# Performance work log

Hardware: AMD Instinct MI355X
Metric: run time of the kernel (lower is better)

## Reference

```python
"""Hybrid bidirectional encoder trunk: DEPTH interleaved residual layers.

Layer i uses token mixer (i mod 3): 0 = dilated sliding-window attention
(LongNet mixture of dilations), 1 = short gated convolution (LFM2 style),
2 = grouped-query attention with 2-D axial rotary (Flux style). Every layer
is followed by a dense squared-ReLU MLP. Pre-RMSNorm before every sub-layer.

Input  x: (BATCH, SEQ, D_MODEL) float32
Output  : (BATCH, SEQ, D_MODEL)
"""
import jax, jax.numpy as jnp
from jax import lax

D_MODEL = 1024
BATCH = 4
SEQ = 8192
DEPTH = 4

N_MIXERS = 3
HEAD_DIM = 64
EPS = 1e-6
NEG_INF = -1e30

A_HEADS = D_MODEL // HEAD_DIM
A_WINDOWS = (128, 512, 2048)
A_DILATIONS = (1, 4, 16)
A_GROUPS = len(A_WINDOWS)
ROPE_THETA = 500000.0
ROPE_DIMS = HEAD_DIM // 4

B_CONV_WIDTH = 3

C_Q_HEADS = D_MODEL // HEAD_DIM
C_KV_HEADS = 4
C_THETA = 10000.0
Q_BLOCK = 128
GRID_W = 64

D_FF = 4 * D_MODEL

N_A = len(range(0, DEPTH, N_MIXERS))
N_B = len(range(1, DEPTH, N_MIXERS))
N_C = len(range(2, DEPTH, N_MIXERS))


def rms_norm(x, g):
    xf = x.astype(jnp.float32)
    y = xf * lax.rsqrt(jnp.mean(xf * xf, axis=-1, keepdims=True) + EPS)
    return (y * g.astype(jnp.float32)).astype(x.dtype)


def rope_angles(pos, dim, theta):
    inv = theta ** (-jnp.arange(0, dim, 2, dtype=jnp.float32) / dim)
    ang = pos.astype(jnp.float32)[:, None] * inv[None, :]
    return jnp.cos(ang), jnp.sin(ang)


def apply_rope(x, cos, sin):
    half = x.shape[-1] // 2
    xf = x.astype(jnp.float32)
    x1, x2 = xf[..., :half], xf[..., half:]
    c, s = cos[:, None, :], sin[:, None, :]
    return jnp.concatenate([x1 * c - x2 * s, x2 * c + x1 * s], axis=-1).astype(x.dtype)


def partial_rope(x, cos, sin):
    return jnp.concatenate([apply_rope(x[..., :ROPE_DIMS], cos, sin), x[..., ROPE_DIMS:]], axis=-1)


def dilated_group(q, k, v, dilation, radius):
    """Bidirectional dilated window attention for one (window, dilation) group.

    Query t attends to keys t + dilation * j, j in [-radius, radius]. Keys are
    gathered by stride: the sequence is split into `dilation` residue streams
    (t = m * dilation + r), inside which the pattern is a plain band of radius
    `radius`, evaluated in banded blocks of `radius` queries x 3*radius keys.
    q, k, v: (B, S, H, Dh). Returns unnormalised numerator (B,S,H,Dh) f32,
    softmax denominator (B,S,H) f32 and row max (B,S,H) f32.
    """
    B, S, H, Dh = q.shape
    L = S // dilation
    nb = -(-L // radius)
    Lp = nb * radius

    def split(t):
        t = jnp.moveaxis(t.reshape(B, L, dilation, H, Dh), 2, 1)
        return jnp.pad(t, ((0, 0), (0, 0), (0, Lp - L), (0, 0), (0, 0)))

    def band(t):
        tp = jnp.pad(t, ((0, 0), (0, 0), (radius, radius), (0, 0), (0, 0)))
        tb = tp.reshape(B, dilation, nb + 2, radius, H, Dh)
        return jnp.concatenate([tb[:, :, :-2], tb[:, :, 1:-1], tb[:, :, 2:]], axis=3)

    qb = split(q).reshape(B, dilation, nb, radius, H, Dh)
    kb = band(split(k))
    vb = band(split(v))

    q_idx = jnp.arange(Lp).reshape(nb, radius)
    k_idx = jnp.arange(nb)[:, None] * radius - radius + jnp.arange(3 * radius)[None, :]
    mask = ((jnp.abs(q_idx[:, :, None] - k_idx[:, None, :]) <= radius)
            & (k_idx[:, None, :] >= 0) & (k_idx[:, None, :] < L))

    s = jnp.einsum('bdnqhe,bdnkhe->bdnqhk', qb, kb).astype(jnp.float32) * (HEAD_DIM ** -0.5)
    s = jnp.where(mask[None, None, :, :, None, :], s, NEG_INF)
    mx = jnp.max(s, axis=-1)
    p = jnp.exp(s - mx[..., None])
    den = jnp.sum(p, axis=-1)
    num = jnp.einsum('bdnqhk,bdnkhe->bdnqhe', p, vb.astype(jnp.float32))

    def unsplit(t):
        rest = t.shape[4:]
        t = t.reshape((B, dilation, Lp) + rest)[:, :, :L]
        return jnp.moveaxis(t, 1, 2).reshape((B, S) + rest)

    return unsplit(num), unsplit(den), unsplit(mx)


def mixer_a(h, w_qkv, q_gain, k_gain, w_o, cos, sin):
    B, S, _ = h.shape
    qkv = (h @ w_qkv).reshape(B, S, A_GROUPS, 3, A_HEADS, HEAD_DIM)
    nums, dens, mxs = [], [], []
    for g in range(A_GROUPS):
        dil = A_DILATIONS[g]
        radius = A_WINDOWS[g] // (2 * dil)
        q = partial_rope(rms_norm(qkv[:, :, g, 0], q_gain[g]), cos, sin)
        k = partial_rope(rms_norm(qkv[:, :, g, 1], k_gain[g]), cos, sin)
        v = qkv[:, :, g, 2]
        num, den, mx = dilated_group(q, k, v, dil, radius)
        nums.append(num); dens.append(den); mxs.append(mx)
    mx = jnp.stack(mxs, 0)
    wts = jnp.exp(mx - jnp.max(mx, axis=0, keepdims=True))
    num = jnp.sum(wts[..., None] * jnp.stack(nums, 0), axis=0)
    den = jnp.sum(wts * jnp.stack(dens, 0), axis=0)
    o = (num / den[..., None]).astype(h.dtype).reshape(B, S, D_MODEL)
    return o @ w_o


def mixer_b(h, w_in, conv_w, w_out):
    b_gate, c_gate, xt = jnp.split(h @ w_in, 3, axis=-1)
    u = c_gate * xt
    y = lax.conv_general_dilated(u, conv_w[:, None, :].astype(u.dtype), window_strides=(1,),
                                 padding=((1, 1),), dimension_numbers=('NWC', 'WIO', 'NWC'),
                                 feature_group_count=D_MODEL)
    return (b_gate * y) @ w_out


def axial_rope(x, cos_r, sin_r, cos_c, sin_c):
    half = HEAD_DIM // 2
    return jnp.concatenate([apply_rope(x[..., :half], cos_r, sin_r),
                            apply_rope(x[..., half:], cos_c, sin_c)], axis=-1)


def mixer_c(h, w_qkv, q_gain, k_gain, w_o):
    B, S, _ = h.shape
    rows = S // GRID_W
    row_id = jnp.repeat(jnp.arange(rows), GRID_W)
    col_id = jnp.tile(jnp.arange(GRID_W), rows)
    cos_r, sin_r = rope_angles(row_id, HEAD_DIM // 2, C_THETA)
    cos_c, sin_c = rope_angles(col_id, HEAD_DIM // 2, C_THETA)

    qkv = h @ w_qkv
    nq, nk = C_Q_HEADS * HEAD_DIM, C_KV_HEADS * HEAD_DIM
    q = qkv[..., :nq].reshape(B, S, C_Q_HEADS, HEAD_DIM)
    k = qkv[..., nq:nq + nk].reshape(B, S, C_KV_HEADS, HEAD_DIM)
    v = qkv[..., nq + nk:].reshape(B, S, C_KV_HEADS, HEAD_DIM)
    q = axial_rope(rms_norm(q, q_gain), cos_r, sin_r, cos_c, sin_c)
    k = axial_rope(rms_norm(k, k_gain), cos_r, sin_r, cos_c, sin_c)

    grp = C_Q_HEADS // C_KV_HEADS
    nblk = S // Q_BLOCK
    qb = jnp.moveaxis(q.reshape(B, nblk, Q_BLOCK, C_KV_HEADS, grp, HEAD_DIM), 1, 0)

    def attend(qblk):
        s = jnp.einsum('bqhgd,bkhd->bhgqk', qblk, k).astype(jnp.float32) * (HEAD_DIM ** -0.5)
        p = jax.nn.softmax(s, axis=-1)
        return jnp.einsum('bhgqk,bkhd->bqhgd', p.astype(v.dtype), v)

    o = lax.map(attend, qb)
    o = jnp.moveaxis(o, 0, 1).reshape(B, S, D_MODEL)
    return o @ w_o


def mlp_sq_relu(h, w1, w2):
    return jnp.square(jax.nn.relu(h @ w1)) @ w2


def setup_inputs(seed: int = 0) -> dict:
    key = jax.random.key(seed)
    ks = jax.random.split(key, 20)
    D, Dh = D_MODEL, HEAD_DIM
    nrm = lambda k, shape, fan_in: jax.random.normal(k, shape, jnp.float32) * (fan_in ** -0.5)
    gain = lambda k, shape: 1.0 + 0.02 * jax.random.normal(k, shape, jnp.float32)
    c_cols = (C_Q_HEADS + 2 * C_KV_HEADS) * Dh
    return {
        "x": jax.random.normal(ks[0], (BATCH, SEQ, D), jnp.float32),
        "norm1": gain(ks[1], (DEPTH, D)),
        "norm2": gain(ks[2], (DEPTH, D)),
        "a_wqkv": nrm(ks[3], (N_A, D, A_GROUPS * 3 * D), D),
        "a_q_gain": gain(ks[4], (N_A, A_GROUPS, Dh)),
        "a_k_gain": gain(ks[5], (N_A, A_GROUPS, Dh)),
        "a_wo": nrm(ks[6], (N_A, D, D), D),
        "b_win": nrm(ks[7], (N_B, D, 3 * D), D),
        "b_conv": nrm(ks[8], (N_B, B_CONV_WIDTH, D), B_CONV_WIDTH),
        "b_wout": nrm(ks[9], (N_B, D, D), D),
        "c_wqkv": nrm(ks[10], (N_C, D, c_cols), D),
        "c_q_gain": gain(ks[11], (N_C, Dh)),
        "c_k_gain": gain(ks[12], (N_C, Dh)),
        "c_wo": nrm(ks[13], (N_C, D, D), D),
        "mlp_w1": nrm(ks[14], (DEPTH, D, D_FF), D),
        "mlp_w2": nrm(ks[15], (DEPTH, D_FF, D), D_FF),
    }


def reference(x, norm1, norm2, a_wqkv, a_q_gain, a_k_gain, a_wo, b_win, b_conv, b_wout,
              c_wqkv, c_q_gain, c_k_gain, c_wo, mlp_w1, mlp_w2):
    S = x.shape[1]
    cos, sin = rope_angles(jnp.arange(S), ROPE_DIMS, ROPE_THETA)
    h = x
    for i in range(DEPTH):
        kind, j = i % N_MIXERS, i // N_MIXERS
        y = rms_norm(h, norm1[i])
        if kind == 0:
            y = mixer_a(y, a_wqkv[j], a_q_gain[j], a_k_gain[j], a_wo[j], cos, sin)
        elif kind == 1:
            y = mixer_b(y, b_win[j], b_conv[j], b_wout[j])
        else:
            y = mixer_c(y, c_wqkv[j], c_q_gain[j], c_k_gain[j], c_wo[j])
        h = h + y
        h = h + mlp_sq_relu(rms_norm(h, norm2[i]), mlp_w1[i], mlp_w2[i])
    return h
```

## Files before the change

kernel.hip:

```cpp
#include <hip/hip_runtime.h>
#include <hip/hip_cooperative_groups.h>
#include <hip/hip_bf16.h>
#include <cstdio>
#include <cstdint>
#include <cmath>
namespace cg = cooperative_groups;
namespace pg8 {
#define PG8_LAS __attribute__((address_space(3)))
typedef unsigned short bf16_t;
typedef short bf16x8 __attribute__((ext_vector_type(8)));
typedef float f32x4 __attribute__((ext_vector_type(4)));
typedef unsigned u32x4 __attribute__((ext_vector_type(4)));
constexpr int BM = 256, BK = 64, HALF = 128, HTB = HALF * BK * 2  , STAGE_BYTES = 8 * HTB, NXCD = 8, WGM = 8;

__host__ __device__ __forceinline__ int lds_byte(int r, int c) { const int st = (r >> 4) * 2 + (c >> 5), rr = r & 15, cc = c & 31, ob = rr * 64 + cc * 2; return st * 1024 + (ob ^ (((ob >> 9) & 1) << 5)); }
__host__ __device__ __forceinline__ void stage_rc(int b, int& R, int& C) { const int st = b / 1024, sb = b % 1024, swz = sb ^ (((sb >> 9) & 1) << 5); R = (st >> 1) * 16 + swz / 64; C = (st & 1) * 32 + (swz % 64) / 2; }
__host__ __device__ __forceinline__ int perm32(int rho) { const int n = rho >> 4, i = rho & 15; return 8 * (i >> 2) + 4 * n + (i & 3); }

struct Unit { int pm, pn; };
struct Gemm { const bf16_t* A; const bf16_t* Bt; int M, N, K; };

struct StaticOrder {
    int nM, nN, nwg, G, c;
    __host__ __device__ void init(int M, int N, int G_, int c_) { nM = M / BM; nN = N / BM; nwg = nM * nN; G = G_; c = c_; }
    __host__ __device__ bool next(int i, Unit& u) const {
        const long L = (long)i * G + c; if (L >= nwg) return false;
        int wgid = (int)L; { const int q = nwg / NXCD, r = nwg % NXCD, xcd = wgid % NXCD, off = wgid / NXCD; wgid = (xcd < r ? xcd * (q + 1) : r * (q + 1) + (xcd - r) * q) + off; }
        const int nig = WGM * nN, gid = wgid / nig, fm = gid * WGM, gsz = (nM - fm) < WGM ? (nM - fm) : WGM;
        u.pm = fm + ((wgid % nig) % gsz); u.pn = (wgid % nig) / gsz; return true;
    }
    __device__ __forceinline__ void a_ready(const Unit&) const {}
    __device__ __forceinline__ void done(const Unit&) const {}
};
typedef unsigned u32x2 __attribute__((ext_vector_type(2)));
typedef float f32x2e_t __attribute__((ext_vector_type(2))); typedef __bf16 bf16x2e_t __attribute__((ext_vector_type(2)));
__device__ __forceinline__ unsigned cvt_pk_bf16(float lo, float hi) { f32x2e_t v = {lo, hi}; bf16x2e_t b = __builtin_convertvector(v, bf16x2e_t); return __builtin_bit_cast(unsigned, b); }
template <int ACT  > struct EpiStore {
    static constexpr bool PERM = true, AFTER_DRAIN = false, HEADMAP = false;
    bf16_t* O; int ldc; const float* ssq;
    __device__ __forceinline__ void operator()(const f32x4 (&acc)[2][2][4][2], const Unit& u, int wr, int wc, int fr, int fq) const {
        asm volatile("" : "+v"(fr));
        const int row0 = u.pm * BM + wr * 64 + fr; const int col0 = u.pn * BM + wc * 32 + 8 * fq;
        float rstd[2][4];
#pragma unroll
        for (int ai = 0; ai < 2; ++ai)
#pragma unroll
            for (int m = 0; m < 4; ++m) rstd[ai][m] = ssq[row0 + ai * HALF + m * 16];
#pragma unroll
        for (int ai = 0; ai < 2; ++ai)
#pragma unroll
            for (int m = 0; m < 4; ++m) rstd[ai][m] = __builtin_amdgcn_rsqf(rstd[ai][m] * (1.0f / 1024.0f) + 1e-6f);
#pragma unroll
        for (int ai = 0; ai < 2; ++ai)
#pragma unroll
            for (int m = 0; m < 4; ++m) { bf16_t* rowp = O + (size_t)(row0 + ai * HALF + m * 16) * ldc + col0;
#pragma unroll
                for (int bj = 0; bj < 2; ++bj) { f32x4 v0 = acc[ai][bj][m][0] * rstd[ai][m], v1 = acc[ai][bj][m][1] * rstd[ai][m];
                    if (ACT == 1) {
#pragma unroll
                        for (int e = 0; e < 4; ++e) { const float a = fmaxf(v0[e], 0.f), b = fmaxf(v1[e], 0.f); v0[e] = a * a; v1[e] = b * b; } }
                    u32x4 w; w.x = cvt_pk_bf16(v0[0], v0[1]); w.y = cvt_pk_bf16(v0[2], v0[3]); w.z = cvt_pk_bf16(v1[0], v1[1]); w.w = cvt_pk_bf16(v1[2], v1[3]);
                    *(u32x4*)(rowp + bj * HALF) = w; } }
    }
};
template <bool NORM> struct EpiResid {
    static constexpr bool PERM = false, AFTER_DRAIN = false, HEADMAP = false;
    const float* base; float* out; int ldc; bf16_t* Yb; float* ssq;
    __device__ __forceinline__ void operator()(const f32x4 (&acc)[2][2][4][2], const Unit& u, int wr, int wc, int fr, int fq) const {
        asm volatile("" : "+v"(fr), "+v"(fq));
        const int col0 = u.pn * BM + wc * 32 + 4 * fq;
#pragma unroll
        for (int ab = 0; ab < 4; ++ab) { const int ai = ab >> 1, mb = (ab & 1) * 2;
            f32x4 bs[2][2][2];
#pragma unroll
            for (int mm = 0; mm < 2; ++mm) { const int m = mb + mm; const size_t off = (size_t)(u.pm * BM + ai * HALF + wr * 64 + m * 16 + fr) * ldc + col0;
#pragma unroll
                for (int bj = 0; bj < 2; ++bj)
#pragma unroll
                    for (int n = 0; n < 2; ++n) bs[mm][bj][n] = *(const f32x4*)(base + off + bj * HALF + n * 16); }
#pragma unroll
            for (int mm = 0; mm < 2; ++mm) { const int m = mb + mm; const int r = ai * HALF + wr * 64 + m * 16 + fr; const size_t off = (size_t)(u.pm * BM + r) * ldc + col0; float ssum = 0.f;
#pragma unroll
                for (int bj = 0; bj < 2; ++bj)
#pragma unroll
                    for (int n = 0; n < 2; ++n) { const f32x4 o = bs[mm][bj][n] + acc[ai][bj][m][n]; *(f32x4*)(out + off + bj * HALF + n * 16) = o;
                        if (NORM) { u32x2 w; w.x = cvt_pk_bf16(o[0], o[1]); w.y = cvt_pk_bf16(o[2], o[3]); *(u32x2*)(Yb + off + bj * HALF + n * 16) = w; ssum += (o[0] * o[0] + o[1] * o[1]) + (o[2] * o[2] + o[3] * o[3]); } }
                if (NORM) { ssum += __shfl_xor(ssum, 16); ssum += __shfl_xor(ssum, 32); if (fq == 0) atomicAdd(ssq + u.pm * BM + r, ssum); } }
            asm volatile("" ::: "memory");
        }
    }
};

template <int MODE> struct EpiQK {
    static constexpr bool PERM = true, AFTER_DRAIN = false, HEADMAP = true;
    bf16_t* O; int ldc; const float* ssq; const float* qg; const float* kg; const float* tcos; const float* tsin; float qscale;
    __device__ __forceinline__ void operator()(const f32x4 (&acc)[2][2][4][2], const Unit& u, int wr, int wc, int fr, int fq) const {
        asm volatile("" : "+v"(fr), "+v"(fq));
        const int kind = (MODE == 1) ? (u.pn >> 2) : (u.pn < 4 ? 0 : u.pn - 3);
        const int row0 = u.pm * BM + wr * 64 + fr; const int col0 = u.pn * BM + 64 * wc + 8 * fq;
        float sc[2][4];
#pragma unroll
        for (int ai = 0; ai < 2; ++ai)
#pragma unroll
            for (int m = 0; m < 4; ++m) sc[ai][m] = ssq[row0 + ai * HALF + m * 16];
#pragma unroll
        for (int ai = 0; ai < 2; ++ai)
#pragma unroll
            for (int m = 0; m < 4; ++m) sc[ai][m] = __builtin_amdgcn_rsqf(sc[ai][m] * (1.0f / 1024.0f) + 1e-6f);
        if (kind == 2) {
#pragma unroll
            for (int ai = 0; ai < 2; ++ai)
#pragma unroll
                for (int m = 0; m < 4; ++m) { const int row = row0 + ai * HALF + m * 16; bf16_t* rowp = O + (size_t)row * ldc + col0;
#pragma unroll
                    for (int bj = 0; bj < 2; ++bj) { const f32x4 v0 = acc[ai][bj][m][0] * sc[ai][m], v1 = acc[ai][bj][m][1] * sc[ai][m];
                        u32x4 w; w.x = cvt_pk_bf16(v0[0], v0[1]); w.y = cvt_pk_bf16(v0[2], v0[3]); w.z = cvt_pk_bf16(v1[0], v1[1]); w.w = cvt_pk_bf16(v1[2], v1[3]);
                        *(u32x4*)(rowp + bj * 32) = w; } }
            return;
        }
        const float* g = (kind == 0) ? qg : kg; const float qs = (kind == 0) ? qscale : 1.f;
        f32x4 gv[2][2];
#pragma unroll
        for (int bj = 0; bj < 2; ++bj)
#pragma unroll
            for (int n = 0; n < 2; ++n) gv[bj][n] = *(const f32x4*)(g + 32 * bj + 8 * fq + 4 * n) * qs;
        float ss[2][4];
#pragma unroll
        for (int ai = 0; ai < 2; ++ai)
#pragma unroll
            for (int m = 0; m < 4; ++m) { float s2 = 0.f;
#pragma unroll
                for (int bj = 0; bj < 2; ++bj)
#pragma unroll
                    for (int n = 0; n < 2; ++n) { const f32x4 a = acc[ai][bj][m][n]; s2 += (a[0] * a[0] + a[1] * a[1]) + (a[2] * a[2] + a[3] * a[3]); }
                ss[ai][m] = s2; }
#pragma unroll
        for (int ai = 0; ai < 2; ++ai)
#pragma unroll
            for (int m = 0; m < 4; ++m) ss[ai][m] += __shfl_xor(ss[ai][m], 16);
#pragma unroll
        for (int ai = 0; ai < 2; ++ai)
#pragma unroll
            for (int m = 0; m < 4; ++m) ss[ai][m] += __shfl_xor(ss[ai][m], 32);
#pragma unroll
        for (int ai = 0; ai < 2; ++ai)
#pragma unroll
            for (int m = 0; m < 4; ++m) { const float r1 = sc[ai][m]; sc[ai][m] = r1 * __builtin_amdgcn_rsqf(ss[ai][m] * (r1 * r1) * (1.0f / 64.0f) + 1e-6f); }
        const float sgn = (MODE == 1) ? ((fq & 1) ? 1.f : -1.f) : ((fq & 2) ? 1.f : -1.f);
        constexpr int RB = 1;
#pragma unroll
        for (int ab = 0; ab < 8 / RB; ++ab) { const int ai = (ab * RB) >> 2, mb = (ab * RB) & 3;
            f32x4 cv[RB][(MODE == 1) ? 2 : 4], sv[RB][(MODE == 1) ? 2 : 4];
#pragma unroll
            for (int mm = 0; mm < RB; ++mm) { const int m = mb + mm; const int s = (row0 + ai * HALF + m * 16) & 8191;
                if (MODE == 1) {
#pragma unroll
                    for (int n = 0; n < 2; ++n) { if (fq < 2) { cv[mm][n] = *(const f32x4*)(tcos + s * 8 + 4 * n); sv[mm][n] = *(const f32x4*)(tsin + s * 8 + 4 * n) * sgn; } else { cv[mm][n] = (f32x4){1.f, 1.f, 1.f, 1.f}; sv[mm][n] = (f32x4){0.f, 0.f, 0.f, 0.f}; } }
                } else {
#pragma unroll
                    for (int bj = 0; bj < 2; ++bj) { const int pos = (bj == 0) ? (s >> 6) : (s & 63);
#pragma unroll
// ... 337 lines not shown
  #undef PKW
  #undef PAF
  #undef VFR
  #undef PIN
  #undef MX3
  #undef GAPA
  #undef GAPB
  #undef EX
  #undef VRD
  #undef KRD
  #undef STEP
  #undef ENDW
  {auto rr=__builtin_amdgcn_permlane32_swap(__float_as_uint(l_reg),__float_as_uint(l_reg),false,false);l_reg=__uint_as_float(rr[0])+__uint_as_float(rr[1]);}
  if(hi==0)wsf[32+r32]=l_reg;asm volatile("s_waitcnt lgkmcnt(0)":::"memory");
  float rli[16];
  #pragma unroll
  for(int r=0;r<16;++r)rli[r]=__builtin_amdgcn_rcpf(wsf[32+crow(r,hi)]);
  bf16*Ow=O+(rowbase+q0+wid*QBLK)*OP;
  { bf16*stg=(bf16*)(shm+LDS_OST)+wid*2048;
    #pragma unroll
    for(int r=0;r<16;++r){const int orow=crow(r,hi);
      #pragma unroll
      for(int d0=0;d0<2;++d0)stg[orow*64+d0*32+r32]=__float2bfloat16(o[d0][r]*rli[r]);}
    asm volatile("s_waitcnt lgkmcnt(0)":::"memory");
    #pragma unroll
    for(int i=0;i<4;++i){const int row=i*8+(lane>>3),ch=lane&7; const u32x4 v=*(const u32x4*)(stg+row*64+ch*8); ATTN_STORE16(Ow+(long)row*OP+ch*8,v);} }
  asm volatile("s_waitcnt lgkmcnt(0)\n\ts_barrier":::"memory");
  #undef DMA_K
  #undef DMA_V
  #undef CMASK
  #undef START
  #undef RESC
  #undef ROT
}
constexpr int ATTN_LDS_BYTES=LDS_BYTES;
#undef SBAR
#undef WAIT_BAR
}
#define LAS __attribute__((address_space(3)))
typedef unsigned short bf16;
typedef unsigned v4u __attribute__((ext_vector_type(4)));
typedef float f32x4 __attribute__((ext_vector_type(4)));
typedef float f32x16 __attribute__((ext_vector_type(16)));
typedef short bf16x8 __attribute__((ext_vector_type(8)));
typedef short s16x4 __attribute__((ext_vector_type(4)));
#define LDS_WAIT() asm volatile("s_waitcnt lgkmcnt(0)" ::: "memory")

constexpr int NWAVES = 8, NTHR = 512;
constexpr int M_TOK = 32768, SEQ = 8192, DMODEL = 1024, DFF = 4096;
constexpr int LDS_BYTES = 147456;
constexpr float RMS_EPS = 1e-6f;
constexpr float C2 = 0.125f * 1.4426950408889634f;
constexpr size_t MiB = 1u << 20;
constexpr size_t WS_SSQ = 0;
constexpr size_t WS_TAB = 1 * MiB;
constexpr size_t WS_LSE = 2 * MiB;
constexpr size_t WS_W = 4 * MiB;
constexpr size_t WS_Y = 122 * MiB;
constexpr size_t WS_O = 186 * MiB;
constexpr size_t WS_BIG = 250 * MiB;
constexpr size_t WS_END = 506 * MiB;
constexpr size_t WO_AQKV = 0, WO_AWO = 18874368, WO_BIN = 20971520, WO_BOUT = 24117248, WO_CQKV = 25165824, WO_CWO = 26738688, WO_W1 = 27787264, WO_W2 = 44564480, WO_END = 61341696;
static_assert(WS_W + WO_END * 2 <= WS_Y, "weights fit");
constexpr int TAB_ACOS = 0, TAB_ASIN = 65536, TAB_CCOS = 131072, TAB_CSIN = 131072 + 2048;

__device__ __forceinline__ unsigned f2bf(float f) { unsigned u = __builtin_bit_cast(unsigned, f); return (u + 0x7fffu + ((u >> 16) & 1u)) >> 16; }
__device__ __forceinline__ unsigned pk2(float lo, float hi) { return f2bf(lo) | (f2bf(hi) << 16); }
__device__ __forceinline__ float bflo(unsigned w) { return __builtin_bit_cast(float, w << 16); }
__device__ __forceinline__ float bfhi(unsigned w) { return __builtin_bit_cast(float, w & 0xffff0000u); }
__device__ __forceinline__ float wave_sum(float v) {
#pragma unroll
    for (int o = 1; o < 64; o <<= 1) v += __shfl_xor(v, o);
    return v;
}

__device__ __forceinline__ void tr_item(const float* W, const float* gain, int K, int N, bf16* WT, LAS float* scr, int item, int lane) {
    const int nblk = N / 32, kb = item / nblk, nb = item % nblk, k0 = 64 * kb, n0 = 32 * nb;
    float wv[32];
#pragma unroll
    for (int i = 0; i < 32; ++i) { const int kk = 2 * i + (lane >> 5); wv[i] = W[(size_t)(k0 + kk) * N + n0 + (lane & 31)]; }
    if (gain) {
#pragma unroll
        for (int i = 0; i < 32; ++i) wv[i] *= gain[k0 + 2 * i + (lane >> 5)];
    }
#pragma unroll
    for (int i = 0; i < 32; ++i) scr[(2 * i + (lane >> 5)) * 33 + (lane & 31)] = wv[i];
    LDS_WAIT(); asm volatile("" ::: "memory");
    const int c = lane & 7;
#pragma unroll
    for (int j = 0; j < 4; ++j) { const int n = (lane >> 3) + 8 * j; const LAS float* s = scr + (8 * c) * 33 + n;
        v4u o; o.x = pk2(s[0 * 33], s[1 * 33]); o.y = pk2(s[2 * 33], s[3 * 33]); o.z = pk2(s[4 * 33], s[5 * 33]); o.w = pk2(s[6 * 33], s[7 * 33]);
        *(v4u*)(WT + (size_t)(n0 + n) * K + k0 + 8 * c) = o; }
    LDS_WAIT(); asm volatile("" ::: "memory");
}
__device__ __forceinline__ void sincos_tab(double x, float& c, float& s) {
    const double n = rint(x * 0.15915494309189533577);
    double r = fma(-n, 6.283185307179586232, x); r = fma(-n, 2.449293598294706414e-16, r);
    const double r2 = r * r;
    double ts = r, ss = r, tc = 1.0, sc = 1.0;
#pragma unroll
    for (int k = 1; k <= 14; ++k) { ts *= r2 * (-1.0 / (double)((2 * k) * (2 * k + 1))); ss += ts; tc *= r2 * (-1.0 / (double)((2 * k - 1) * (2 * k))); sc += tc; }
    c = (float)sc; s = (float)ss;
}
__device__ __forceinline__ void norm_row(const float* xrow, bf16* orow, int lane) {
    const f32x4* xr = (const f32x4*)xrow + lane;
    f32x4 v[4]; float s = 0.f;
#pragma unroll
    for (int j = 0; j < 4; ++j) { v[j] = xr[64 * j]; s += (v[j].x * v[j].x + v[j].y * v[j].y) + (v[j].z * v[j].z + v[j].w * v[j].w); }
    const float rstd = 1.f / sqrtf(wave_sum(s) * (1.f / DMODEL) + RMS_EPS);
    unsigned long long* o8 = (unsigned long long*)orow + lane;
#pragma unroll
    for (int j = 0; j < 4; ++j) o8[64 * j] = (unsigned long long)pk2(v[j].x * rstd, v[j].y * rstd) | ((unsigned long long)pk2(v[j].z * rstd, v[j].w * rstd) << 32);
}
__device__ __forceinline__ void xprep_phase(const float* src, bf16* dst, float* ssq, int gw, int NGW, int lane) {
    for (int m = gw; m < M_TOK; m += NGW) {
        const f32x4* xr = (const f32x4*)(src + (size_t)m * DMODEL) + lane; f32x4 v[4]; float s = 0.f;
#pragma unroll
        for (int j = 0; j < 4; ++j) { v[j] = xr[64 * j]; s += (v[j].x * v[j].x + v[j].y * v[j].y) + (v[j].z * v[j].z + v[j].w * v[j].w); }
        s = wave_sum(s); if (lane == 0) ssq[m] = s;
        unsigned long long* o8 = (unsigned long long*)(dst + (size_t)m * DMODEL) + lane;
#pragma unroll
        for (int j = 0; j < 4; ++j) o8[64 * j] = (unsigned long long)pk2(v[j].x, v[j].y) | ((unsigned long long)pk2(v[j].z, v[j].w) << 32);
    }
}

template <int KIND> __device__ __forceinline__ void qknorm_phase(bf16* buf, const float* qg, const float* kg, const float* tab, int gtid, int NTH) {
    constexpr int NSLOT = KIND == 0 ? 32 : 20, PITCH = KIND == 0 ? 3072 : 1536;
    const int total = M_TOK * NSLOT * 2;
    for (int idx = gtid; idx < total; idx += NTH) {
        const int half = idx & 1, hr = idx >> 1, hs = hr % NSLOT, row = hr / NSLOT;
        bf16* p = buf + (size_t)row * PITCH + hs * 64 + half * 32;
        v4u w[4];
#pragma unroll
        for (int j = 0; j < 4; ++j) w[j] = *(const v4u*)(p + 8 * j);
        float x[32];
#pragma unroll
        for (int j = 0; j < 4; ++j) { x[8 * j + 0] = bflo(w[j].x); x[8 * j + 1] = bfhi(w[j].x); x[8 * j + 2] = bflo(w[j].y); x[8 * j + 3] = bfhi(w[j].y);
                                      x[8 * j + 4] = bflo(w[j].z); x[8 * j + 5] = bfhi(w[j].z); x[8 * j + 6] = bflo(w[j].w); x[8 * j + 7] = bfhi(w[j].w); }
        float ss = 0.f;
#pragma unroll
        for (int i = 0; i < 32; ++i) ss += x[i] * x[i];
        ss += __shfl_xor(ss, 1);
        const float rs = 1.f / sqrtf(ss * (1.f / 64.f) + RMS_EPS);
        const bool isq = hs < 16;
        const float* g = (isq ? qg : kg) + half * 32;
#pragma unroll
        for (int j = 0; j < 8; ++j) { const f32x4 gv = *(const f32x4*)(g + 4 * j); x[4 * j] *= rs * gv.x; x[4 * j + 1] *= rs * gv.y; x[4 * j + 2] *= rs * gv.z; x[4 * j + 3] *= rs * gv.w; }
        const int s = row & (SEQ - 1);
        if (KIND == 0) {
            if (half == 0) {
                const float* ct = tab + TAB_ACOS + s * 8; const float* st = tab + TAB_ASIN + s * 8;
#pragma unroll
                for (int j = 0; j < 2; ++j) { const f32x4 cv = *(const f32x4*)(ct + 4 * j), sv = *(const f32x4*)(st + 4 * j);
#pragma unroll
                    for (int e = 0; e < 4; ++e) { const int i = 4 * j + e; const float a = x[i], b = x[i + 8]; x[i] = a * cv[e] - b * sv[e]; x[i + 8] = b * cv[e] + a * sv[e]; } }
            }
        } else {
            const int pos = half == 0 ? (s >> 6) : (s & 63);
            const float* ct = tab + TAB_CCOS + pos * 16; const float* st = tab + TAB_CSIN + pos * 16;
#pragma unroll
            for (int j = 0; j < 4; ++j) { const f32x4 cv = *(const f32x4*)(ct + 4 * j), sv = *(const f32x4*)(st + 4 * j);
#pragma unroll
                for (int e = 0; e < 4; ++e) { const int i = 4 * j + e; const float a = x[i], b = x[i + 16]; x[i] = a * cv[e] - b * sv[e]; x[i + 16] = b * cv[e] + a * sv[e]; } }
        }
        const float qs = isq ? C2 : 1.f;
#pragma unroll
        for (int j = 0; j < 4; ++j) { v4u o; o.x = pk2(x[8 * j] * qs, x[8 * j + 1] * qs); o.y = pk2(x[8 * j + 2] * qs, x[8 * j + 3] * qs); o.z = pk2(x[8 * j + 4] * qs, x[8 * j + 5] * qs); o.w = pk2(x[8 * j + 6] * qs, x[8 * j + 7] * qs);
            *(v4u*)(p + 8 * j) = o; }
    }
}

__device__ __forceinline__ void convgate_phase(const bf16* in, const float* cw, bf16* out, int gtid, int NTH) {
// ... 177 lines not shown
    nloc = mine > 0u ? mine : 1u; nx = cnt > 0u ? cnt : 1u;
}

__device__ __forceinline__ void xcd_barrier(const XcdBarrier& b) {
    asm volatile("s_waitcnt vmcnt(0)" ::: "memory");
    __syncthreads();
    if (threadIdx.x == 0) {
        unsigned* bar = b.bar;
        __builtin_amdgcn_s_waitcnt(0);
        unsigned nloc = b.st[0], nx = b.st[1];
        if (nloc == 0u) { xcd_barrier_complete(bar, b.x, nloc, nx); b.st[0] = nloc; b.st[1] = nx; }
        const unsigned old = xb_add(&bar[XB_XSUB(b.x)], 1u);
        const unsigned gen = old / nloc;
        if (old + 1u == (gen + 1u) * nloc) {
            __builtin_amdgcn_fence(__ATOMIC_RELEASE, "agent");
            asm volatile("s_waitcnt vmcnt(0)" ::: "memory");
            const unsigned og = xb_add(&bar[XB_TOP], 1u);
            const unsigned tg = og / nx;
            if (og + 1u == (tg + 1u) * nx) xb_add(&bar[XB_TOPGEN], 1u);
            else XB_SPIN(xb_ld(&bar[XB_TOPGEN]) == tg, bar);
            __builtin_amdgcn_fence(__ATOMIC_ACQUIRE, "agent");
            xb_add(&bar[XB_XGEN(b.x)], 1u);
            asm volatile("s_waitcnt vmcnt(0)" ::: "memory");
        } else {
            XB_SPIN(xb_ld(&bar[XB_XGEN(b.x)]) == gen, bar);
            __builtin_amdgcn_fence(__ATOMIC_ACQUIRE, "agent");
            asm volatile("s_waitcnt vmcnt(0)" ::: "memory");
        }
    }
    __syncthreads();
}

struct Args { const float* in[16]; float* out; unsigned char* ws; double baseA, baseC; };
enum { I_X = 0, I_N1, I_N2, I_AWQKV, I_AQG, I_AKG, I_AWO, I_BWIN, I_BCONV, I_BWOUT, I_CWQKV, I_CQG, I_CKG, I_CWO, I_W1, I_W2 };

#ifndef RES_ALIGN
#define RES_ALIGN true
#endif
typedef __attribute__((address_space(4))) const unsigned char* kargp_t;
__device__ __forceinline__ const float* arg_in(int i) { kargp_t ka = (kargp_t)__builtin_amdgcn_kernarg_segment_ptr(); asm volatile("" : "+s"(ka)); return *(const float* __attribute__((address_space(4))) const*)(ka + 8 * i); }
__device__ __forceinline__ float* arg_out() { kargp_t ka = (kargp_t)__builtin_amdgcn_kernarg_segment_ptr(); asm volatile("" : "+s"(ka)); return *(float* __attribute__((address_space(4))) const*)(ka + 128); }
__device__ __forceinline__ unsigned char* arg_ws() { kargp_t ka = (kargp_t)__builtin_amdgcn_kernarg_segment_ptr(); asm volatile("" : "+s"(ka)); return *(unsigned char* __attribute__((address_space(4))) const*)(ka + 136); }
__device__ __forceinline__ double arg_base(int i) { kargp_t ka = (kargp_t)__builtin_amdgcn_kernarg_segment_ptr(); asm volatile("" : "+s"(ka)); return *(const double __attribute__((address_space(4)))*)(ka + 144 + 8 * i); }
#define PH_IDS() int tid = threadIdx.x; asm volatile("" : "+v"(tid)); const int lane = tid & 63; const int wave = __builtin_amdgcn_readfirstlane(tid >> 6); \
    int G = gridDim.x, bx = blockIdx.x; asm volatile("" : "+s"(G), "+s"(bx)); \
    const int gw = bx * NWAVES + wave, NGW = G * NWAVES, gtid = bx * NTHR + tid, NTH = G * NTHR; (void)lane; (void)gw; (void)NGW; (void)gtid; (void)NTH; \
    unsigned char* ws = arg_ws(); (void)ws
#define WT_ ((bf16*)(ws + WS_W))
#define Y_ ((bf16*)(ws + WS_Y))
#define OB_ ((bf16*)(ws + WS_O))
#define BIG_ ((bf16*)(ws + WS_BIG))
#define TAB_ ((float*)(ws + WS_TAB))
#define LSE_ ((float*)(ws + WS_LSE))
#define SSQ_(i) ((float*)(ws + WS_SSQ) + (size_t)(i) * M_TOK)

constexpr size_t WS_BAR = WS_TAB + 768 * 1024;
constexpr int MISC_OFF = LDS_BYTES - 64;
#define XSYNC_() do { XcdBarrier b_; b_.bar = (unsigned*)(arg_ws() + WS_BAR); b_.x = xb_xcc_id(); b_.st = (volatile LAS unsigned*)(ldsp + MISC_OFF); xcd_barrier(b_); } while (0)
#ifdef PROBE_DUP_SYNC
#define GSYNC() do { XSYNC_(); XSYNC_(); } while (0)
#else
#define GSYNC() XSYNC_()
#endif
__global__ void __launch_bounds__(NTHR, 2) fwd_megakernel(Args args) {
    extern __shared__ __attribute__((aligned(16))) unsigned char lds[];
    cg::grid_group grid = cg::this_grid();
    LAS unsigned char* ldsp = (LAS unsigned char*)lds;
    (void)args;
    if (threadIdx.x < 16) ((LAS unsigned*)(ldsp + MISC_OFF))[threadIdx.x] = 0u;
    __syncthreads();

#ifdef PROBE_DUP_P0
    for (int rep_ = 0; rep_ < 2; ++rep_)
#endif
    {
        PH_IDS();
        LAS float* scr = (LAS float*)(ldsp + wave * 16384);
        const float* n1 = arg_in(I_N1); const float* n2 = arg_in(I_N2);
        bf16* Wt = WT_;
        constexpr int NITEMS = 29952;
        for (int it = gw; it < NITEMS; it += NGW) {
            int r = it;
            if (r < 9216) { const int j = r / 4608; tr_item(arg_in(I_AWQKV) + (size_t)j * 9437184, n1 + (3 * j) * 1024, 1024, 9216, Wt + WO_AQKV + (size_t)j * 9437184, scr, r % 4608, lane); continue; } r -= 9216;
            if (r < 1024) { const int j = r / 512; tr_item(arg_in(I_AWO) + (size_t)j * 1048576, nullptr, 1024, 1024, Wt + WO_AWO + (size_t)j * 1048576, scr, r % 512, lane); continue; } r -= 1024;
            if (r < 1536) { tr_item(arg_in(I_BWIN), n1 + 1024, 1024, 3072, Wt + WO_BIN, scr, r, lane); continue; } r -= 1536;
            if (r < 512) { tr_item(arg_in(I_BWOUT), nullptr, 1024, 1024, Wt + WO_BOUT, scr, r, lane); continue; } r -= 512;
            if (r < 768) { tr_item(arg_in(I_CWQKV), n1 + 2048, 1024, 1536, Wt + WO_CQKV, scr, r, lane); continue; } r -= 768;
            if (r < 512) { tr_item(arg_in(I_CWO), nullptr, 1024, 1024, Wt + WO_CWO, scr, r, lane); continue; } r -= 512;
            if (r < 8192) { const int i = r / 2048; tr_item(arg_in(I_W1) + (size_t)i * 4194304, n2 + i * 1024, 1024, 4096, Wt + WO_W1 + (size_t)i * 4194304, scr, r % 2048, lane); continue; } r -= 8192;
            { const int i = r / 2048; tr_item(arg_in(I_W2) + (size_t)i * 4194304, nullptr, 4096, 1024, Wt + WO_W2 + (size_t)i * 4194304, scr, r % 2048, lane); }
        }
        float* tab = TAB_; const double baseA = arg_base(0), baseC = arg_base(1);
        for (int e = gtid; e < 65536 + 2048; e += NTH) {
            if (e < 65536) { const int s = e >> 3, i = e & 7; double inv = 1.0; for (int q = 0; q < i; ++q) inv *= baseA;
                const float ang = (float)s * (float)inv; float c, sn; sincos_tab((double)ang, c, sn); tab[TAB_ACOS + e] = c; tab[TAB_ASIN + e] = sn; }
            else { const int e2 = e - 65536, s = e2 >> 4, i = e2 & 15; double inv = 1.0; for (int q = 0; q < i; ++q) inv *= baseC;
                const float ang = (float)s * (float)inv; float c, sn; sincos_tab((double)ang, c, sn); tab[TAB_CCOS + e2] = c; tab[TAB_CSIN + e2] = sn; }
        }
        { float* z = SSQ_(1); for (int e = gtid; e < 7 * M_TOK; e += NTH) z[e] = 0.f; }
        if (bx == 0) { unsigned* bw = (unsigned*)(ws + WS_BAR); for (int e = tid; e < XCD_BAR_WORDS; e += NTHR) bw[e] = 0u; }
        xprep_phase(arg_in(I_X), Y_, SSQ_(0), gw, NGW, lane);
    }
    grid.sync();
    (void)xcd_barrier_post((unsigned*)(arg_ws() + WS_BAR), (volatile LAS unsigned*)(ldsp + MISC_OFF));

    for (int layer = 0; layer < 4; ++layer) {
        const int kind = layer % 3, jA = layer / 3;
        const int nsub = (kind == 0) ? 3 : 1;
        for (int sub = 0; sub < nsub; ++sub) {
            {
                PH_IDS();
                const bf16* Bt; int N;
                if (kind == 0) { Bt = WT_ + WO_AQKV + (size_t)jA * 9437184 + (size_t)sub * 3072 * 1024; N = 3072; }
                else if (kind == 1) { Bt = WT_ + WO_BIN; N = 3072; }
                else { Bt = WT_ + WO_CQKV; N = 1536; }
                pg8::Gemm g{Y_, Bt, M_TOK, N, DMODEL}; pg8::StaticOrder S; S.init(M_TOK, N, G, bx);
                if (kind == 0) { pg8::EpiQK<1> E{BIG_, N, SSQ_(2 * layer), arg_in(I_AQG) + (jA * 3 + sub) * 64, arg_in(I_AKG) + (jA * 3 + sub) * 64, TAB_ + TAB_ACOS, TAB_ + TAB_ASIN, C2};
                    pg8::gemm_phase<pg8::EpiQK<1>, pg8::StaticOrder, true, true>(ldsp, g, S, E);
#ifdef PROBE_DUP_GEMM0
                    __syncthreads(); pg8::gemm_phase<pg8::EpiQK<1>, pg8::StaticOrder, true, true>(ldsp, g, S, E);
#endif
                }
                else if (kind == 1) { pg8::EpiStore<0> E{BIG_, N, SSQ_(2 * layer)}; pg8::gemm_phase<pg8::EpiStore<0>, pg8::StaticOrder, true, true>(ldsp, g, S, E); }
                else { pg8::EpiQK<2> E{BIG_, N, SSQ_(2 * layer), arg_in(I_CQG), arg_in(I_CKG), TAB_ + TAB_CCOS, TAB_ + TAB_CSIN, C2};
                    pg8::gemm_phase<pg8::EpiQK<2>, pg8::StaticOrder, true, true>(ldsp, g, S, E); }
            }
            GSYNC();
            if (kind == 0) {
                {
                    PH_IDS();
                    attnA::phase(2 * sub  , sub == 0, BIG_, OB_, LSE_, ldsp, bx, G);
                }
                GSYNC();
            } else if (kind == 1) {
                { PH_IDS(); convgate_phase(BIG_, arg_in(I_BCONV), OB_, gtid, NTH); }
#ifdef PROBE_DUP_CONV
                { PH_IDS(); convgate_phase(BIG_, arg_in(I_BCONV), OB_, gtid, NTH); }
#endif
                GSYNC();
            } else {
                {
                    PH_IDS();
                    const bf16* BIG = BIG_; bf16* Ob = OB_;
                    const int nun = (G == 256) ? 8 : (2048 - bx + G - 1) / G;
#ifdef PROBE_DUP_ATTC
                    for (int i2 = 0; i2 < 2 * nun; ++i2) { const int i = i2 >> 1;
#else
                    for (int i = 0; i < nun; ++i) {
#endif
                        int b, hq, qb;
                        if (G == 256) { const int xcd = bx & 7, grp = 2 * xcd + (i >> 2); b = grp >> 2; hq = (grp & 3) * 4 + (i & 3); qb = bx >> 3; }
                        else { const int ui = bx + i * G; b = ui >> 9; hq = (ui >> 5) & 15; qb = ui & 31; }
                        const int hkv = hq >> 2;
                        attn_body::attn_unit<8>(b, qb, (const attn_body::bf16*)(BIG + hq * 64), (const attn_body::bf16*)(BIG + 1024 + hkv * 64), (const attn_body::bf16*)(BIG + 1280 + hkv * 64), (attn_body::bf16*)(Ob + hq * 64), (char*)lds);
                    }
                }
                GSYNC();
            }
        }
        {
            PH_IDS();
            const bf16* Bt = (kind == 0) ? WT_ + WO_AWO + (size_t)jA * 1048576 : (kind == 1) ? WT_ + WO_BOUT : WT_ + WO_CWO;
            float* hout = arg_out();
            const float* resid_base = (layer == 0) ? arg_in(I_X) : hout;
            pg8::Gemm g{OB_, Bt, M_TOK, DMODEL, DMODEL}; pg8::StaticOrder S; S.init(M_TOK, DMODEL, G, bx);
#ifdef PROBE_DUP_OUTP
            { pg8::EpiResid<false> E2{resid_base, (float*)BIG_, DMODEL, nullptr, nullptr}; pg8::gemm_phase<pg8::EpiResid<false>, pg8::StaticOrder, true, true>(ldsp, g, S, E2); __syncthreads(); }
#endif
            pg8::EpiResid<true> E{resid_base, hout, DMODEL, Y_, SSQ_(2 * layer + 1)};
            pg8::gemm_phase<pg8::EpiResid<true>, pg8::StaticOrder, RES_ALIGN, true>(ldsp, g, S, E);
        }
        GSYNC();
        {
            PH_IDS();
            pg8::Gemm g{Y_, WT_ + WO_W1 + (size_t)layer * 4194304, M_TOK, DFF, DMODEL}; pg8::StaticOrder S; S.init(M_TOK, DFF, G, bx);
            pg8::EpiStore<1> E{BIG_, DFF, SSQ_(2 * layer + 1)};
            pg8::gemm_phase<pg8::EpiStore<1>, pg8::StaticOrder, true, true>(ldsp, g, S, E);
#ifdef PROBE_DUP_W1
            __syncthreads(); pg8::gemm_phase<pg8::EpiStore<1>, pg8::StaticOrder, true, true>(ldsp, g, S, E);
#endif
        }
        GSYNC();
        {
            PH_IDS();
            float* hout = arg_out();
            pg8::Gemm g{BIG_, WT_ + WO_W2 + (size_t)layer * 4194304, M_TOK, DMODEL, DFF}; pg8::StaticOrder S; S.init(M_TOK, DMODEL, G, bx);
#ifdef PROBE_DUP_W2
            { pg8::EpiResid<false> E2{hout, (float*)Y_, DMODEL, nullptr, nullptr}; pg8::gemm_phase<pg8::EpiResid<false>, pg8::StaticOrder, true, true>(ldsp, g, S, E2); grid.sync(); }
#endif
            if (layer < 3) { pg8::EpiResid<true> E{hout, hout, DMODEL, Y_, SSQ_(2 * layer + 2)}; pg8::gemm_phase<pg8::EpiResid<true>, pg8::StaticOrder, RES_ALIGN, true>(ldsp, g, S, E); }
            else { pg8::EpiResid<false> E{hout, hout, DMODEL, nullptr, nullptr}; pg8::gemm_phase<pg8::EpiResid<false>, pg8::StaticOrder, RES_ALIGN, true>(ldsp, g, S, E); }
        }
        if (layer < 3) GSYNC();
    }
}

extern "C" void kernel_launch(void* const* d_in, const int* in_sizes, int n_in, void* d_out, int out_size, void* d_ws, size_t ws_size, hipStream_t stream) {
    static int grid = 0;
    if (grid == 0) {
        if (n_in != 16 || in_sizes[0] != M_TOK * DMODEL || out_size != M_TOK * DMODEL || ws_size < WS_END) {
            fprintf(stderr, "kernel_launch: unexpected shapes: n_in %d in0 %d out %d ws %zu (need %zu)\n", n_in, n_in > 0 ? in_sizes[0] : -1, out_size, ws_size, (size_t)WS_END); grid = -1; return; }
        int dev = 0, cus = 0, per_cu = 0;
        hipGetDevice(&dev); hipDeviceGetAttribute(&cus, hipDeviceAttributeMultiprocessorCount, dev);
        hipFuncSetAttribute((const void*)fwd_megakernel, hipFuncAttributeMaxDynamicSharedMemorySize, LDS_BYTES);
        if (hipOccupancyMaxActiveBlocksPerMultiprocessor(&per_cu, (const void*)fwd_megakernel, NTHR, LDS_BYTES) != hipSuccess || per_cu < 1) { fprintf(stderr, "kernel_launch: occupancy query says %d\n", per_cu); per_cu = 1; }
        (void)hipGetLastError();
        grid = cus * 1;
    }
    if (grid < 0) return;
    Args a{};
    for (int i = 0; i < 16; ++i) a.in[i] = (const float*)d_in[i];
    a.out = (float*)d_out; a.ws = (unsigned char*)d_ws;
    a.baseA = pow(500000.0, -1.0 / 8.0); a.baseC = pow(10000.0, -1.0 / 16.0);
    void* kargs[] = {&a};
    hipError_t e = hipLaunchCooperativeKernel((const void*)fwd_megakernel, dim3(grid), dim3(NTHR), kargs, LDS_BYTES, stream);
    if (e != hipSuccess) fprintf(stderr, "kernel_launch: cooperative launch failed: %s (grid %d)\n", hipGetErrorString(e), grid);
}
```

Measured before the change: 6.288 ms.

## Keep residual stream in bf16 and make row sum-of-squares deterministic with fixed-point atomics

The fp32 residual stream in the output buffer is dropped. The residual is now held only as the bf16 Y buffer, and each residual epilogue reads and writes bf16 in place, with only the final layer writing fp32 output. This roughly halves the epilogue traffic of the residual GEMMs and removes the separate fp32 read and write per row. Row sum-of-squares accumulation moves to 64-bit integer fixed-point atomics, which makes the result independent of atomic ordering. In exchange the residual is re-rounded to bf16 at every layer, which adds accuracy risk, and the epilogues now use the permuted layout.

```diff
diff --git a/kernel.hip b/kernel.hip
--- a/kernel.hip
+++ b/kernel.hip
@@ -33,11 +33,12 @@
     __device__ __forceinline__ void done(const Unit&) const {}
 };
 typedef unsigned u32x2 __attribute__((ext_vector_type(2)));
+constexpr float SSQ_SCALE = 16777216.0f, SSQ_INV = 1.0f / (16777216.0f * 1024.0f);
 typedef float f32x2e_t __attribute__((ext_vector_type(2))); typedef __bf16 bf16x2e_t __attribute__((ext_vector_type(2)));
 __device__ __forceinline__ unsigned cvt_pk_bf16(float lo, float hi) { f32x2e_t v = {lo, hi}; bf16x2e_t b = __builtin_convertvector(v, bf16x2e_t); return __builtin_bit_cast(unsigned, b); }
 template <int ACT  > struct EpiStore {
     static constexpr bool PERM = true, AFTER_DRAIN = false, HEADMAP = false;
-    bf16_t* O; int ldc; const float* ssq;
+    bf16_t* O; int ldc; const unsigned long long* ssq;
     __device__ __forceinline__ void operator()(const f32x4 (&acc)[2][2][4][2], const Unit& u, int wr, int wc, int fr, int fq) const {
         asm volatile("" : "+v"(fr));
         const int row0 = u.pm * BM + wr * 64 + fr; const int col0 = u.pn * BM + wc * 32 + 8 * fq;
@@ -45,11 +46,11 @@
 #pragma unroll
         for (int ai = 0; ai < 2; ++ai)
 #pragma unroll
-            for (int m = 0; m < 4; ++m) rstd[ai][m] = ssq[row0 + ai * HALF + m * 16];
+            for (int m = 0; m < 4; ++m) rstd[ai][m] = (float)ssq[row0 + ai * HALF + m * 16];
 #pragma unroll
         for (int ai = 0; ai < 2; ++ai)
 #pragma unroll
-            for (int m = 0; m < 4; ++m) rstd[ai][m] = __builtin_amdgcn_rsqf(rstd[ai][m] * (1.0f / 1024.0f) + 1e-6f);
+            for (int m = 0; m < 4; ++m) rstd[ai][m] = __builtin_amdgcn_rsqf(rstd[ai][m] * SSQ_INV + 1e-6f);
 #pragma unroll
         for (int ai = 0; ai < 2; ++ai)
 #pragma unroll
@@ -63,29 +64,35 @@
                     *(u32x4*)(rowp + bj * HALF) = w; } }
     }
 };
-template <bool NORM> struct EpiResid {
-    static constexpr bool PERM = false, AFTER_DRAIN = false, HEADMAP = false;
-    const float* base; float* out; int ldc; bf16_t* Yb; float* ssq;
+template <int MODE> struct EpiResid {
+    static constexpr bool PERM = true, AFTER_DRAIN = false, HEADMAP = false;
+    const float* basef; float* outf; bf16_t* Yb; unsigned long long* ssq; int ldc;
     __device__ __forceinline__ void operator()(const f32x4 (&acc)[2][2][4][2], const Unit& u, int wr, int wc, int fr, int fq) const {
         asm volatile("" : "+v"(fr), "+v"(fq));
-        const int col0 = u.pn * BM + wc * 32 + 4 * fq;
+        const int row0 = u.pm * BM + wr * 64 + fr, col0 = u.pn * BM + wc * 32 + 8 * fq;
 #pragma unroll
         for (int ab = 0; ab < 4; ++ab) { const int ai = ab >> 1, mb = (ab & 1) * 2;
-            f32x4 bs[2][2][2];
-#pragma unroll
-            for (int mm = 0; mm < 2; ++mm) { const int m = mb + mm; const size_t off = (size_t)(u.pm * BM + ai * HALF + wr * 64 + m * 16 + fr) * ldc + col0;
-#pragma unroll
-                for (int bj = 0; bj < 2; ++bj)
-#pragma unroll
-                    for (int n = 0; n < 2; ++n) bs[mm][bj][n] = *(const f32x4*)(base + off + bj * HALF + n * 16); }
-#pragma unroll
-            for (int mm = 0; mm < 2; ++mm) { const int m = mb + mm; const int r = ai * HALF + wr * 64 + m * 16 + fr; const size_t off = (size_t)(u.pm * BM + r) * ldc + col0; float ssum = 0.f;
-#pragma unroll
-                for (int bj = 0; bj < 2; ++bj)
-#pragma unroll
-                    for (int n = 0; n < 2; ++n) { const f32x4 o = bs[mm][bj][n] + acc[ai][bj][m][n]; *(f32x4*)(out + off + bj * HALF + n * 16) = o;
-                        if (NORM) { u32x2 w; w.x = cvt_pk_bf16(o[0], o[1]); w.y = cvt_pk_bf16(o[2], o[3]); *(u32x2*)(Yb + off + bj * HALF + n * 16) = w; ssum += (o[0] * o[0] + o[1] * o[1]) + (o[2] * o[2] + o[3] * o[3]); } }
-                if (NORM) { ssum += __shfl_xor(ssum, 16); ssum += __shfl_xor(ssum, 32); if (fq == 0) atomicAdd(ssq + u.pm * BM + r, ssum); } }
+            f32x4 bf[2][2][2]; u32x4 bh[2][2];
+#pragma unroll
+            for (int mm = 0; mm < 2; ++mm) { const size_t off = (size_t)(row0 + ai * HALF + (mb + mm) * 16) * ldc + col0;
+#pragma unroll
+                for (int bj = 0; bj < 2; ++bj) {
+                    if (MODE == 0) { bf[mm][bj][0] = *(const f32x4*)(basef + off + bj * HALF); bf[mm][bj][1] = *(const f32x4*)(basef + off + bj * HALF + 4); }
+                    else bh[mm][bj] = *(const u32x4*)(Yb + off + bj * HALF); } }
+#pragma unroll
+            for (int mm = 0; mm < 2; ++mm) { const int m = mb + mm; const int row = row0 + ai * HALF + m * 16; const size_t off = (size_t)row * ldc + col0; float ssum = 0.f;
+#pragma unroll
+                for (int bj = 0; bj < 2; ++bj) {
+                    f32x4 b0, b1;
+                    if (MODE == 0) { b0 = bf[mm][bj][0]; b1 = bf[mm][bj][1]; }
+                    else { const u32x4 w = bh[mm][bj];
+                        b0 = (f32x4){__builtin_bit_cast(float, w.x << 16), __builtin_bit_cast(float, w.x & 0xffff0000u), __builtin_bit_cast(float, w.y << 16), __builtin_bit_cast(float, w.y & 0xffff0000u)};
+                        b1 = (f32x4){__builtin_bit_cast(float, w.z << 16), __builtin_bit_cast(float, w.z & 0xffff0000u), __builtin_bit_cast(float, w.w << 16), __builtin_bit_cast(float, w.w & 0xffff0000u)}; }
+                    const f32x4 o0 = b0 + acc[ai][bj][m][0], o1 = b1 + acc[ai][bj][m][1];
+                    if (MODE == 2) { *(f32x4*)(outf + off + bj * HALF) = o0; *(f32x4*)(outf + off + bj * HALF + 4) = o1; }
+                    else { u32x4 w; w.x = cvt_pk_bf16(o0[0], o0[1]); w.y = cvt_pk_bf16(o0[2], o0[3]); w.z = cvt_pk_bf16(o1[0], o1[1]); w.w = cvt_pk_bf16(o1[2], o1[3]); *(u32x4*)(Yb + off + bj * HALF) = w;
+                        ssum += ((o0[0] * o0[0] + o0[1] * o0[1]) + (o0[2] * o0[2] + o0[3] * o0[3])) + ((o1[0] * o1[0] + o1[1] * o1[1]) + (o1[2] * o1[2] + o1[3] * o1[3])); } }
+                if (MODE != 2) { ssum += __shfl_xor(ssum, 16); ssum += __shfl_xor(ssum, 32); if (fq == 0) atomicAdd(ssq + row, (unsigned long long)(ssum * SSQ_SCALE)); } }
             asm volatile("" ::: "memory");
         }
     }
@@ -93,7 +100,7 @@
 
 template <int MODE> struct EpiQK {
     static constexpr bool PERM = true, AFTER_DRAIN = false, HEADMAP = true;
-    bf16_t* O; int ldc; const float* ssq; const float* qg; const float* kg; const float* tcos; const float* tsin; float qscale;
+    bf16_t* O; int ldc; const unsigned long long* ssq; const float* qg; const float* kg; const float* tcos; const float* tsin; float qscale;
     __device__ __forceinline__ void operator()(const f32x4 (&acc)[2][2][4][2], const Unit& u, int wr, int wc, int fr, int fq) const {
         asm volatile("" : "+v"(fr), "+v"(fq));
         const int kind = (MODE == 1) ? (u.pn >> 2) : (u.pn < 4 ? 0 : u.pn - 3);
@@ -102,11 +109,11 @@
 #pragma unroll
         for (int ai = 0; ai < 2; ++ai)
 #pragma unroll
-            for (int m = 0; m < 4; ++m) sc[ai][m] = ssq[row0 + ai * HALF + m * 16];
+            for (int m = 0; m < 4; ++m) sc[ai][m] = (float)ssq[row0 + ai * HALF + m * 16];
 #pragma unroll
         for (int ai = 0; ai < 2; ++ai)
 #pragma unroll
-            for (int m = 0; m < 4; ++m) sc[ai][m] = __builtin_amdgcn_rsqf(sc[ai][m] * (1.0f / 1024.0f) + 1e-6f);
+            for (int m = 0; m < 4; ++m) sc[ai][m] = __builtin_amdgcn_rsqf(sc[ai][m] * SSQ_INV + 1e-6f);
         if (kind == 2) {
 #pragma unroll
             for (int ai = 0; ai < 2; ++ai)
@@ -550,14 +557,14 @@
 constexpr float RMS_EPS = 1e-6f;
 constexpr float C2 = 0.125f * 1.4426950408889634f;
 constexpr size_t MiB = 1u << 20;
-constexpr size_t WS_SSQ = 0;
+constexpr size_t WS_SSQ = 506 * MiB;
 constexpr size_t WS_TAB = 1 * MiB;
 constexpr size_t WS_LSE = 2 * MiB;
 constexpr size_t WS_W = 4 * MiB;
 constexpr size_t WS_Y = 122 * MiB;
 constexpr size_t WS_O = 186 * MiB;
 constexpr size_t WS_BIG = 250 * MiB;
-constexpr size_t WS_END = 506 * MiB;
+constexpr size_t WS_END = 508 * MiB;
 constexpr size_t WO_AQKV = 0, WO_AWO = 18874368, WO_BIN = 20971520, WO_BOUT = 24117248, WO_CQKV = 25165824, WO_CWO = 26738688, WO_W1 = 27787264, WO_W2 = 44564480, WO_END = 61341696;
 static_assert(WS_W + WO_END * 2 <= WS_Y, "weights fit");
 constexpr int TAB_ACOS = 0, TAB_ASIN = 65536, TAB_CCOS = 131072, TAB_CSIN = 131072 + 2048;
@@ -610,12 +617,12 @@
 #pragma unroll
     for (int j = 0; j < 4; ++j) o8[64 * j] = (unsigned long long)pk2(v[j].x * rstd, v[j].y * rstd) | ((unsigned long long)pk2(v[j].z * rstd, v[j].w * rstd) << 32);
 }
-__device__ __forceinline__ void xprep_phase(const float* src, bf16* dst, float* ssq, int gw, int NGW, int lane) {
+__device__ __forceinline__ void xprep_phase(const float* src, bf16* dst, unsigned long long* ssq, int gw, int NGW, int lane) {
     for (int m = gw; m < M_TOK; m += NGW) {
         const f32x4* xr = (const f32x4*)(src + (size_t)m * DMODEL) + lane; f32x4 v[4]; float s = 0.f;
 #pragma unroll
         for (int j = 0; j < 4; ++j) { v[j] = xr[64 * j]; s += (v[j].x * v[j].x + v[j].y * v[j].y) + (v[j].z * v[j].z + v[j].w * v[j].w); }
-        s = wave_sum(s); if (lane == 0) ssq[m] = s;
+        s = wave_sum(s); if (lane == 0) ssq[m] = (unsigned long long)(s * 16777216.0f);
         unsigned long long* o8 = (unsigned long long*)(dst + (size_t)m * DMODEL) + lane;
 #pragma unroll
         for (int j = 0; j < 4; ++j) o8[64 * j] = (unsigned long long)pk2(v[j].x, v[j].y) | ((unsigned long long)pk2(v[j].z, v[j].w) << 32);
@@ -899,7 +906,7 @@
 #define BIG_ ((bf16*)(ws + WS_BIG))
 #define TAB_ ((float*)(ws + WS_TAB))
 #define LSE_ ((float*)(ws + WS_LSE))
-#define SSQ_(i) ((float*)(ws + WS_SSQ) + (size_t)(i) * M_TOK)
+#define SSQ_(i) ((unsigned long long*)(ws + WS_SSQ) + (size_t)(i) * M_TOK)
 
 constexpr size_t WS_BAR = WS_TAB + 768 * 1024;
 constexpr int MISC_OFF = LDS_BYTES - 64;
@@ -944,7 +951,7 @@
             else { const int e2 = e - 65536, s = e2 >> 4, i = e2 & 15; double inv = 1.0; for (int q = 0; q < i; ++q) inv *= baseC;
                 const float ang = (float)s * (float)inv; float c, sn; sincos_tab((double)ang, c, sn); tab[TAB_CCOS + e2] = c; tab[TAB_CSIN + e2] = sn; }
         }
-        { float* z = SSQ_(1); for (int e = gtid; e < 7 * M_TOK; e += NTH) z[e] = 0.f; }
+        { unsigned long long* z = SSQ_(1); for (int e = gtid; e < 7 * M_TOK; e += NTH) z[e] = 0ull; }
         if (bx == 0) { unsigned* bw = (unsigned*)(ws + WS_BAR); for (int e = tid; e < XCD_BAR_WORDS; e += NTHR) bw[e] = 0u; }
         xprep_phase(arg_in(I_X), Y_, SSQ_(0), gw, NGW, lane);
     }
@@ -1008,14 +1015,9 @@
         {
             PH_IDS();
             const bf16* Bt = (kind == 0) ? WT_ + WO_AWO + (size_t)jA * 1048576 : (kind == 1) ? WT_ + WO_BOUT : WT_ + WO_CWO;
-            float* hout = arg_out();
-            const float* resid_base = (layer == 0) ? arg_in(I_X) : hout;
             pg8::Gemm g{OB_, Bt, M_TOK, DMODEL, DMODEL}; pg8::StaticOrder S; S.init(M_TOK, DMODEL, G, bx);
-#ifdef PROBE_DUP_OUTP
-            { pg8::EpiResid<false> E2{resid_base, (float*)BIG_, DMODEL, nullptr, nullptr}; pg8::gemm_phase<pg8::EpiResid<false>, pg8::StaticOrder, true, true>(ldsp, g, S, E2); __syncthreads(); }
-#endif
-            pg8::EpiResid<true> E{resid_base, hout, DMODEL, Y_, SSQ_(2 * layer + 1)};
-            pg8::gemm_phase<pg8::EpiResid<true>, pg8::StaticOrder, RES_ALIGN, true>(ldsp, g, S, E);
+            if (layer == 0) { pg8::EpiResid<0> E{arg_in(I_X), nullptr, Y_, SSQ_(2 * layer + 1), DMODEL}; pg8::gemm_phase<pg8::EpiResid<0>, pg8::StaticOrder, true, true>(ldsp, g, S, E); }
+            else { pg8::EpiResid<1> E{nullptr, nullptr, Y_, SSQ_(2 * layer + 1), DMODEL}; pg8::gemm_phase<pg8::EpiResid<1>, pg8::StaticOrder, true, true>(ldsp, g, S, E); }
         }
         GSYNC();
         {
@@ -1030,13 +1032,9 @@
         GSYNC();
         {
             PH_IDS();
-            float* hout = arg_out();
             pg8::Gemm g{BIG_, WT_ + WO_W2 + (size_t)layer * 4194304, M_TOK, DMODEL, DFF}; pg8::StaticOrder S; S.init(M_TOK, DMODEL, G, bx);
-#ifdef PROBE_DUP_W2
-            { pg8::EpiResid<false> E2{hout, (float*)Y_, DMODEL, nullptr, nullptr}; pg8::gemm_phase<pg8::EpiResid<false>, pg8::StaticOrder, true, true>(ldsp, g, S, E2); grid.sync(); }
-#endif
-            if (layer < 3) { pg8::EpiResid<true> E{hout, hout, DMODEL, Y_, SSQ_(2 * layer + 2)}; pg8::gemm_phase<pg8::EpiResid<true>, pg8::StaticOrder, RES_ALIGN, true>(ldsp, g, S, E); }
-            else { pg8::EpiResid<false> E{hout, hout, DMODEL, nullptr, nullptr}; pg8::gemm_phase<pg8::EpiResid<false>, pg8::StaticOrder, RES_ALIGN, true>(ldsp, g, S, E); }
+            if (layer < 3) { pg8::EpiResid<1> E{nullptr, nullptr, Y_, SSQ_(2 * layer + 2), DMODEL}; pg8::gemm_phase<pg8::EpiResid<1>, pg8::StaticOrder, true, true>(ldsp, g, S, E); }
+            else { pg8::EpiResid<2> E{nullptr, arg_out(), Y_, nullptr, DMODEL}; pg8::gemm_phase<pg8::EpiResid<2>, pg8::StaticOrder, true, true>(ldsp, g, S, E); }
         }
         if (layer < 3) GSYNC();
     }
```

Result: faster. 5.990 ms (-4.7%).
